# Performance work log

Measured on AMD Instinct MI355X. Metric: run time of the kernel, lower is better.

## Reference

```python
import math
import jax, jax.numpy as jnp
from jax import lax

D_MODEL = 1024
BATCH = 2
SEQ = 8192
DEPTH = 1
DEC_BATCH = 128
DEC_SEQ = 1
PAST_LEN = 2048

HEAD_DIM_A = 64
N_HEADS_A = 6
D_A = N_HEADS_A * HEAD_DIM_A
D_B = D_MODEL - D_A
N_HEADS_B = 4
HEAD_DIM_B = D_B // N_HEADS_B
DILATED_BRANCHES = ((128, 1), (512, 4), (2048, 16))
WINDOW_MAX = 2048
N_BUCKETS = 32
REL_MAX_DIST = 2048
CONV_W = 4
MLSTM_CHUNK = 128
D_FF = 4 * D_MODEL
N_GATES = 2 * N_HEADS_B
D_IN = 3 * D_A + 2 * D_B + N_GATES
SPLITS = [D_A, 2 * D_A, 3 * D_A, 3 * D_A + D_B, 3 * D_A + 2 * D_B]
EPS = 1e-6
NEG = -1e30


def rmsnorm(x, g):
    xf = x.astype(jnp.float32)
    y = xf * lax.rsqrt(jnp.mean(xf * xf, axis=-1, keepdims=True) + EPS)
    return (y * g.astype(jnp.float32)).astype(x.dtype)


def t5_bucket(dist):
    max_exact = N_BUCKETS // 2
    df = jnp.maximum(dist, 1).astype(jnp.float32)
    large = max_exact + (jnp.log(df / max_exact) / math.log(REL_MAX_DIST / max_exact)
                         * (N_BUCKETS - max_exact)).astype(jnp.int32)
    large = jnp.minimum(large, N_BUCKETS - 1)
    return jnp.where(dist < max_exact, dist, large)


def dilated_prompt(q, k, v, rel_bias, window, dil):
    B, S, H, E = q.shape
    nk = window // dil
    blk = nk
    unit = blk * dil
    s_pad = -(-S // unit) * unit
    nb = s_pad // unit
    padw = ((0, 0), (0, s_pad - S), (0, 0), (0, 0))

    def to_blocks(t):
        return jnp.pad(t, padw).reshape(B, nb, blk, dil, H, E)

    def with_prev(t):
        prev = jnp.pad(t, ((0, 0), (1, 0), (0, 0), (0, 0), (0, 0), (0, 0)))[:, :-1]
        return jnp.concatenate([prev, t], axis=2)

    qb = to_blocks(q)
    kc = with_prev(to_blocks(k))
    vc = with_prev(to_blocks(v))
    qi = jnp.arange(blk)[:, None]
    ki = jnp.arange(2 * blk)[None, :]
    j = qi + blk - ki
    band = (j >= 0) & (j <= nk)
    blk_idx = jnp.arange(nb)[:, None, None]
    mask = band[None] & (blk_idx * blk + ki[None] - blk >= 0)
    bias = rel_bias[t5_bucket(jnp.clip(j, 0, None) * dil)].astype(jnp.float32)
    bias = bias.transpose(2, 0, 1)
    scale = 1.0 / math.sqrt(E)
    s = jnp.einsum('bnqrhe,bnkrhe->bnrhqk', qb, kc).astype(jnp.float32) * scale + bias
    s = jnp.where(mask[None, :, None, None], s, NEG)
    lse = jax.nn.logsumexp(s, axis=-1)
    p = jnp.exp(s - lse[..., None]).astype(v.dtype)
    o = jnp.einsum('bnrhqk,bnkrhe->bnqrhe', p, vc).reshape(B, s_pad, H, E)[:, :S]
    lse = lse.transpose(0, 1, 4, 2, 3).reshape(B, s_pad, H)[:, :S]
    return o, lse


def dilated_step(q, k_all, v_all, rel_bias, window, dil):
    B, T, H, E = q.shape
    P = k_all.shape[1] - T
    nk = window // dil
    j = jnp.arange(nk + 1)
    idx = P + jnp.arange(T)[:, None] - j[None, :] * dil
    valid = idx >= 0
    idx = jnp.maximum(idx, 0)
    kg = k_all[:, idx]
    vg = v_all[:, idx]
    bias = rel_bias[t5_bucket(j * dil)].astype(jnp.float32).T
    scale = 1.0 / math.sqrt(E)
    s = jnp.einsum('bthe,btjhe->bthj', q, kg).astype(jnp.float32) * scale + bias
    s = jnp.where(valid[None, :, None, :], s, NEG)
    lse = jax.nn.logsumexp(s, axis=-1)
    p = jnp.exp(s - lse[..., None]).astype(v_all.dtype)
    o = jnp.einsum('bthj,btjhe->bthe', p, vg)
    return o, lse


def combine_branches(branches):
    o = jnp.stack([b[0] for b in branches])
    lse = jnp.stack([b[1] for b in branches])
    w = jax.nn.softmax(lse, axis=0).astype(o.dtype)
    return jnp.einsum('gbsh,gbshe->bshe', w, o)


def causal_conv(x, buf, w, b):
    S = x.shape[1]
    xp = jnp.concatenate([buf.astype(x.dtype), x], axis=1)
    y = b + sum(xp[:, i:i + S] * w[i] for i in range(CONV_W))
    return y, xp[:, -(CONV_W - 1):]


def mlstm_cell(q, k, v, i_pre, f_pre, C0, n0, m0):
    B, S, H, E = q.shape
    L = min(MLSTM_CHUNK, S)
    s_pad = -(-S // L) * L
    nc = s_pad // L
    pad = s_pad - S
    f32 = jnp.float32

    def chunks4(t):
        t = jnp.pad(t.astype(f32), ((0, 0), (0, pad), (0, 0), (0, 0)))
        return t.reshape(B, nc, L, H, E).transpose(1, 0, 3, 2, 4)

    def chunks3(t, fill):
        t = jnp.pad(t.astype(f32), ((0, 0), (0, pad), (0, 0)), constant_values=fill)
        return t.reshape(B, nc, L, H).transpose(1, 0, 3, 2)

    logf = jax.nn.log_sigmoid(f_pre.astype(f32))
    xs = (chunks4(q), chunks4(k), chunks4(v), chunks3(i_pre, NEG), chunks3(logf, 0.0))
    causal = jnp.tril(jnp.ones((L, L), dtype=bool))

    def step(carry, inp):
        C, n, m = carry
        qc, kc, vc, ic, fc = inp
        a = jnp.cumsum(fc, axis=-1)
        g = a + m[..., None]
        D = jnp.where(causal, a[..., :, None] - a[..., None, :] + ic[..., None, :], NEG)
        m_t = jnp.maximum(g, jnp.max(D, axis=-1))
        w_state = jnp.exp(g - m_t)
        A = jnp.einsum('bhte,bhse->bhts', qc, kc) * jnp.exp(D - m_t[..., None])
        num = (w_state[..., None] * jnp.einsum('bhvk,bhtk->bhtv', C, qc)
               + jnp.einsum('bhts,bhsv->bhtv', A, vc))
        den = w_state * jnp.einsum('bhk,bhtk->bht', n, qc) + jnp.sum(A, axis=-1)
        h = num / jnp.maximum(jnp.abs(den), jnp.exp(-m_t))[..., None]
        b_tot = a[..., -1]
        wl = b_tot[..., None] - a + ic
        m_new = jnp.maximum(b_tot + m, jnp.max(wl, axis=-1))
        wk = jnp.exp(wl - m_new[..., None])
        decay = jnp.exp(b_tot + m - m_new)
        C_new = decay[..., None, None] * C + jnp.einsum('bhs,bhsv,bhsk->bhvk', wk, vc, kc)
        n_new = decay[..., None] * n + jnp.einsum('bhs,bhsk->bhk', wk, kc)
        return (C_new, n_new, m_new), h

    (C, n, m), hs = lax.scan(step, (C0.astype(f32), n0.astype(f32), m0.astype(f32)), xs)
    h = hs.transpose(1, 0, 3, 2, 4).reshape(B, s_pad, H, E)[:, :S]
    return h, C, n, m


def hybrid_layer(x, win_k, win_v, conv_buf, C0, n0, m0, rel_bias,
                 norm1_g, w_in, gate_bias, conv_w, conv_b, wq_head, wk_head,
                 attn_out_g, mh_norm_g, skip, w_out, norm2_g, w_ff1, w_ff2):
    B, S, _ = x.shape
    h = rmsnorm(x, norm1_g)
    z = h @ w_in
    qa, ka, va, xb, ob, gates = jnp.split(z, SPLITS, axis=-1)
    qa = qa.reshape(B, S, N_HEADS_A, HEAD_DIM_A)
    ka = ka.reshape(B, S, N_HEADS_A, HEAD_DIM_A)
    va = va.reshape(B, S, N_HEADS_A, HEAD_DIM_A)

    if win_k is None:
        branches = [dilated_prompt(qa, ka, va, rel_bias, w, d) for (w, d) in DILATED_BRANCHES]
        P = min(WINDOW_MAX, S)
        new_k = ka[:, S - P:]
        new_v = va[:, S - P:]
    else:
        P = win_k.shape[1]
        k_all = jnp.concatenate([win_k.astype(ka.dtype), ka], axis=1)
        v_all = jnp.concatenate([win_v.astype(va.dtype), va], axis=1)
        branches = [dilated_step(qa, k_all, v_all, rel_bias, w, d) for (w, d) in DILATED_BRANCHES]
        new_k = k_all[:, -P:]
        new_v = v_all[:, -P:]
    out_a = rmsnorm(combine_branches(branches).reshape(B, S, D_A), attn_out_g)

    c, new_conv = causal_conv(xb, conv_buf, conv_w, conv_b)
    c_act = jax.nn.silu(c)
    c_h = c_act.reshape(B, S, N_HEADS_B, HEAD_DIM_B)
    qb = jnp.einsum('bshd,hde->bshe', c_h, wq_head)
    kb = jnp.einsum('bshd,hde->bshe', c_h, wk_head) * (1.0 / math.sqrt(HEAD_DIM_B))
    vb = xb.reshape(B, S, N_HEADS_B, HEAD_DIM_B)
    gates = gates + gate_bias
    i_pre, f_pre = gates[..., :N_HEADS_B], gates[..., N_HEADS_B:]
    hb, C, n, m = mlstm_cell(qb, kb, vb, i_pre, f_pre, C0, n0, m0)
    hb = hb * lax.rsqrt(jnp.mean(hb * hb, axis=-1, keepdims=True) + EPS)
    hb = hb.reshape(B, S, D_B) * mh_norm_g.astype(jnp.float32)
    out_b = jax.nn.sigmoid(ob) * (hb.astype(x.dtype) + skip * c_act)

    x = x + jnp.concatenate([out_a, out_b], axis=-1) @ w_out
    h2 = rmsnorm(x, norm2_g)
    x = x + jnp.square(jax.nn.relu(h2 @ w_ff1)) @ w_ff2
    return x, (new_k, new_v, new_conv, C, n, m)


def setup_inputs(seed: int = 0) -> dict:
    key = jax.random.key(seed)
    ks = jax.random.split(key, 32)
    nrm = jax.random.normal
    f32 = jnp.float32
    win_buf = min(WINDOW_MAX, PAST_LEN)
    gate_bias = jnp.concatenate([
        0.1 * nrm(ks[20], (DEPTH, N_HEADS_B), f32),
        jax.random.uniform(ks[21], (DEPTH, N_HEADS_B), f32, 3.0, 6.0)], axis=-1)
    return {
        "x_prompt": nrm(ks[0], (BATCH, SEQ, D_MODEL), f32),
        "x_sample": nrm(ks[1], (DEC_BATCH, DEC_SEQ, D_MODEL), f32),
        "cache_win_k": nrm(ks[2], (DEPTH, DEC_BATCH, win_buf, N_HEADS_A, HEAD_DIM_A), f32),
        "cache_win_v": nrm(ks[3], (DEPTH, DEC_BATCH, win_buf, N_HEADS_A, HEAD_DIM_A), f32),
        "state_conv": nrm(ks[4], (DEPTH, DEC_BATCH, CONV_W - 1, D_B), f32),
        "state_C": 0.1 * nrm(ks[5], (DEPTH, DEC_BATCH, N_HEADS_B, HEAD_DIM_B, HEAD_DIM_B), f32),
        "state_n": 0.5 * nrm(ks[6], (DEPTH, DEC_BATCH, N_HEADS_B, HEAD_DIM_B), f32),
        "state_m": nrm(ks[7], (DEPTH, DEC_BATCH, N_HEADS_B), f32),
        "rel_bias": 0.5 * nrm(ks[8], (N_BUCKETS, N_HEADS_A), f32),
        "norm1_g": 1.0 + 0.02 * nrm(ks[9], (DEPTH, D_MODEL), f32),
        "w_in": nrm(ks[10], (DEPTH, D_MODEL, D_IN), f32) * D_MODEL ** -0.5,
        "gate_bias": gate_bias,
        "conv_w": 0.5 * nrm(ks[11], (DEPTH, CONV_W, D_B), f32),
        "conv_b": 0.02 * nrm(ks[12], (DEPTH, D_B), f32),
        "wq_head": nrm(ks[13], (DEPTH, N_HEADS_B, HEAD_DIM_B, HEAD_DIM_B), f32) * HEAD_DIM_B ** -0.5,
        "wk_head": nrm(ks[14], (DEPTH, N_HEADS_B, HEAD_DIM_B, HEAD_DIM_B), f32) * HEAD_DIM_B ** -0.5,
        "attn_out_g": 1.0 + 0.02 * nrm(ks[15], (DEPTH, D_A), f32),
        "mh_norm_g": 1.0 + 0.02 * nrm(ks[16], (DEPTH, D_B), f32),
        "skip": 1.0 + 0.02 * nrm(ks[17], (DEPTH, D_B), f32),
        "w_out": nrm(ks[18], (DEPTH, D_MODEL, D_MODEL), f32) * D_MODEL ** -0.5,
        "norm2_g": 1.0 + 0.02 * nrm(ks[19], (DEPTH, D_MODEL), f32),
        "w_ff1": nrm(ks[22], (DEPTH, D_MODEL, D_FF), f32) * D_MODEL ** -0.5,
        "w_ff2": nrm(ks[23], (DEPTH, D_FF, D_MODEL), f32) * D_FF ** -0.5,
        "final_g": 1.0 + 0.02 * nrm(ks[24], (D_MODEL,), f32),
    }


def reference(x_prompt, x_sample, cache_win_k, cache_win_v, state_conv, state_C, state_n, state_m,
              rel_bias, norm1_g, w_in, gate_bias, conv_w, conv_b, wq_head, wk_head,
              attn_out_g, mh_norm_g, skip, w_out, norm2_g, w_ff1, w_ff2, final_g):
    xp, xs = x_prompt, x_sample
    Bp = x_prompt.shape[0]
    sts_p, sts_s = [], []
    for l in range(DEPTH):
        lp = (norm1_g[l], w_in[l], gate_bias[l], conv_w[l], conv_b[l], wq_head[l], wk_head[l],
              attn_out_g[l], mh_norm_g[l], skip[l], w_out[l], norm2_g[l], w_ff1[l], w_ff2[l])
        xp, st_p = hybrid_layer(
            xp, None, None,
            jnp.zeros((Bp, CONV_W - 1, D_B), xp.dtype),
            jnp.zeros((Bp, N_HEADS_B, HEAD_DIM_B, HEAD_DIM_B), jnp.float32),
            jnp.zeros((Bp, N_HEADS_B, HEAD_DIM_B), jnp.float32),
            jnp.zeros((Bp, N_HEADS_B), jnp.float32),
            rel_bias, *lp)
# ... rest of the reference not shown
```

## Files before the change

kernel.hip:

```cpp
#include <hip/hip_runtime.h>
#include <cstdio>
#include <cstdint>

constexpr int DM = 1024, SEQ = 8192, NBATCH = 2, MP = NBATCH * SEQ, NS = 128, MT = MP + NS, MPAD = 16640;
constexpr int DA = 384, DB = 640, HA = 6, HB = 4, EB = 160, DIN = 2440, ZP = 2560, DFF = 4096;
constexpr int ZQ = 0, ZK = 384, ZV = 768, ZX = 1152, ZO = 1792, ZG = 2432;
constexpr int PAST = 2048, NCH = 64, LCH = 128;
constexpr float EPS = 1e-6f;

namespace pg8 {
#define PG8_LAS __attribute__((address_space(3)))
typedef unsigned short bf16_t;
typedef short bf16x8 __attribute__((ext_vector_type(8)));
typedef float f32x4 __attribute__((ext_vector_type(4)));
typedef unsigned u32x4 __attribute__((ext_vector_type(4)));
constexpr int BM = 256, BK = 64, HALF = 128, HTB = HALF * BK * 2  , STAGE_BYTES = 8 * HTB, NXCD = 8, WGM = 8;

__host__ __device__ __forceinline__ int lds_byte(int r, int c) { const int st = (r >> 4) * 2 + (c >> 5), rr = r & 15, cc = c & 31, ob = rr * 64 + cc * 2; return st * 1024 + (ob ^ (((ob >> 9) & 1) << 5)); }
__host__ __device__ __forceinline__ void stage_rc(int b, int& R, int& C) { const int st = b / 1024, sb = b % 1024, swz = sb ^ (((sb >> 9) & 1) << 5); R = (st >> 1) * 16 + swz / 64; C = (st & 1) * 32 + (swz % 64) / 2; }
__host__ __device__ __forceinline__ int perm32(int rho) { const int n = rho >> 4, i = rho & 15; return 8 * (i >> 2) + 4 * n + (i & 3); }

struct Unit { int pm, pn; };
struct Gemm { const bf16_t* A; const bf16_t* Bt; int M, N, K; };

// ... 485 lines not shown
#pragma unroll
        for (int nt = 0; nt < 4; ++nt) { const int col = n0 + 16 * nt + 4 * fq; const f32x4 v = acc[nt] + *(const f32x4*)(xs + (size_t)r * DM + col);
            *(f32x4*)(X1 + (size_t)(MP + r) * DM + col) = v; v2u w; w.x = pk2(v[0], v[1]); w.y = pk2(v[2], v[3]); *(v2u*)(X1B + (size_t)(MP + r) * DM + col) = w;
            ss += (v[0] * v[0] + v[1] * v[1]) + (v[2] * v[2] + v[3] * v[3]); }
        ss += __shfl_xor(ss, 16); ss += __shfl_xor(ss, 32);
        if (fq == 0) SS[(size_t)(MP + r) * 16 + (n0 >> 6)] = ss; } };
struct SEpiFF1 { bf16* H; const float* SS;
    __device__ __forceinline__ void operator()(const f32x4 (&acc)[2], int r, int n0, int fq) const {
        const f32x4* sp = (const f32x4*)(SS + (size_t)(MP + r) * 16); const f32x4 s0 = sp[0], s1 = sp[1], s2 = sp[2], s3 = sp[3];
        const float tot = ((s0[0] + s0[1]) + (s0[2] + s0[3])) + ((s1[0] + s1[1]) + (s1[2] + s1[3])) + ((s2[0] + s2[1]) + (s2[2] + s2[3])) + ((s3[0] + s3[1]) + (s3[2] + s3[3]));
        const float rstd = 1.0f / sqrtf(tot * (1.0f / 1024.0f) + EPS);
#pragma unroll
        for (int nt = 0; nt < 2; ++nt) { const int col = n0 + 16 * nt + 4 * fq; float o[4];
#pragma unroll
            for (int e = 0; e < 4; ++e) { const float a = fmaxf(acc[nt][e] * rstd, 0.f); o[e] = a * a; }
            v2u w; w.x = pk2(o[0], o[1]); w.y = pk2(o[2], o[3]); *(v2u*)(H + (size_t)(MP + r) * DFF + col) = w; } } };
struct SEpiSlab { float* slab;
    __device__ __forceinline__ void operator()(const f32x4 (&acc)[2], int r, int n0, int fq) const {
#pragma unroll
        for (int nt = 0; nt < 2; ++nt) { const int col = n0 + 16 * nt + 4 * fq; *(f32x4*)(slab + (size_t)r * DM + col) = acc[nt]; } } };

__device__ __forceinline__ void p0_transpose_item(const float* W, int K, int N, int Npad, const float* gain, bf16* WT, LAS float* scr, int item, int lane) {
    const int nblk = Npad / 32, kb = item / nblk, nb = item % nblk, k0 = 64 * kb, n0 = 32 * nb;
    const int nn = n0 + (lane & 31);
#pragma unroll
    for (int i = 0; i < 32; ++i) { const int kk = 2 * i + (lane >> 5); float w = nn < N ? W[(size_t)(k0 + kk) * N + nn] : 0.f; if (gain) w *= gain[k0 + kk]; scr[kk * 33 + (lane & 31)] = w; }
    LDS_WAIT(); CFENCE();
    const int c = lane & 7;
#pragma unroll
    for (int j = 0; j < 4; ++j) { const int n = (lane >> 3) + 8 * j; const LAS float* s = scr + (8 * c) * 33 + n;
        v4u o; o.x = pk2(s[0 * 33], s[1 * 33]); o.y = pk2(s[2 * 33], s[3 * 33]); o.z = pk2(s[4 * 33], s[5 * 33]); o.w = pk2(s[6 * 33], s[7 * 33]);
        *(GAS v4u*)(WT + (size_t)(n0 + n) * K + k0 + 8 * c) = o; }
    LDS_WAIT(); CFENCE();
}
__device__ __forceinline__ void p0_prologue(Frame& F) {
    LAS float* scr = (LAS float*)(F.lds + F.wave * 16384);
    const int gw = F.vcu * NWAVES + F.wave, NGW = F.G * NWAVES;
    const int gt = F.vcu * 512 + F.tid, NT = F.G * 512;
    REP(1) {
    constexpr int I_IN = 16 * 80, I_OUT = 16 * 32, I_1 = 16 * 128, I_2 = 64 * 32, NITEMS = I_IN + I_OUT + I_1 + I_2;
    for (int it = gw; it < NITEMS; it += NGW) {
        int r = it;
        if (r < I_IN) { p0_transpose_item(F.in[I_WIN], DM, DIN, ZP, F.in[I_N1G], F.WIN, scr, r, F.lane); continue; } r -= I_IN;
        if (r < I_OUT) { p0_transpose_item(F.in[I_WOUT], DM, DM, DM, nullptr, F.WOUT, scr, r, F.lane); continue; } r -= I_OUT;
        if (r < I_1) { p0_transpose_item(F.in[I_W1], DM, DFF, DFF, F.in[I_N2G], F.W1, scr, r, F.lane); continue; } r -= I_1;
        p0_transpose_item(F.in[I_W2], DFF, DM, DM, nullptr, F.W2, scr, r, F.lane);
    }
    for (int idx = gt; idx < 2 * 102400; idx += NT) { const int mat = idx / 102400, r = idx % 102400, h = r / 25600, e = (r % 25600) / 160, d = r % 160;
        const float s = (mat ? F.in[I_WK] : F.in[I_WQ])[h * 25600 + d * 160 + e] * (mat ? 0.07905694150420949f : 1.0f);
        (mat ? F.WK : F.WQ)[h * 25600 + e * 160 + d] = (bf16)(pk2(s, 0.f) & 0xffffu); }
    for (int m0 = gw; m0 < MT; m0 += 2 * NGW) {
        const int m1 = m0 + NGW; const bool has1 = m1 < MT; const int m1c = has1 ? m1 : m0;
        const float* x0 = m0 < MP ? F.in[I_XP] + (size_t)m0 * DM : F.in[I_XS] + (size_t)(m0 - MP) * DM;
        const float* x1 = m1c < MP ? F.in[I_XP] + (size_t)m1c * DM : F.in[I_XS] + (size_t)(m1c - MP) * DM;
        const GAS f32x4* xr0 = (const GAS f32x4*)x0 + F.lane; const GAS f32x4* xr1 = (const GAS f32x4*)x1 + F.lane;
        f32x4 v[4], u[4]; float s0 = 0.f, s1 = 0.f;
#pragma unroll
        for (int j = 0; j < 4; ++j) { v[j] = xr0[64 * j]; u[j] = xr1[64 * j]; }
#pragma unroll
        for (int j = 0; j < 4; ++j) { s0 += (v[j].x * v[j].x + v[j].y * v[j].y) + (v[j].z * v[j].z + v[j].w * v[j].w); s1 += (u[j].x * u[j].x + u[j].y * u[j].y) + (u[j].z * u[j].z + u[j].w * u[j].w); }
        const float r0 = 1.0f / sqrtf(wave_sum(s0) * (1.f / DM) + EPS), r1 = 1.0f / sqrtf(wave_sum(s1) * (1.f / DM) + EPS);
        GAS unsigned long long* o0 = (GAS unsigned long long*)(F.XN + (size_t)m0 * DM) + F.lane; GAS unsigned long long* o1 = (GAS unsigned long long*)(F.XN + (size_t)m1c * DM) + F.lane;
#pragma unroll
        for (int j = 0; j < 4; ++j) o0[64 * j] = (unsigned long long)pk2(v[j].x * r0, v[j].y * r0) | ((unsigned long long)pk2(v[j].z * r0, v[j].w * r0) << 32);
        if (has1) {
#pragma unroll
            for (int j = 0; j < 4; ++j) o1[64 * j] = (unsigned long long)pk2(u[j].x * r1, u[j].y * r1) | ((unsigned long long)pk2(u[j].z * r1, u[j].w * r1) << 32); }
    }
    for (int idx = gt; idx < NS * 2 * DB; idx += NT) { const int b = idx / (2 * DB), rr = (idx % (2 * DB)) / DB, ch = idx % DB;
        F.out[O_SCONV + (size_t)b * 3 * DB + rr * DB + ch] = F.in[I_SCONV][(size_t)b * 3 * DB + (rr + 1) * DB + ch]; }
    }
}

__device__ __forceinline__ int t5_bucket(int dist) {
    if (dist < 16) return dist;
    const int large = 16 + (int)(logf((float)dist / 16.0f) / 4.852030263919617f * 16.0f);
    return large < 31 ? large : 31;
}
__device__ __forceinline__ void build_bias_table(Frame& F, LAS float* bt) {
    for (int idx = F.tid; idx < 18 * 132; idx += 512) { const int gh = idx / 132, j = idx % 132, g = gh / 6, h = gh % 6;
        bt[idx] = j <= 128 ? F.in[I_RELB][t5_bucket(j << (2 * g)) * 6 + h] : 0.f; }
}
constexpr int VPITCH = 72;
constexpr int P2_BIAS_OFF = 0, P2_VT_OFF = 18 * 132 * 4, P2_VT_WAVE = 32 * VPITCH * 2;
__device__ __forceinline__ void attn_prompt_item(Frame& F, int item, LAS bf16* vl, const LAS float* biasT) {
    const int lane = F.lane, r32 = lane & 31, hi = lane >> 5;
    const int g = item / 3072, rem = item - g * 3072, bh = rem >> 8, tile = rem & 255, b = bh / 6, h = bh - b * 6;
    const int sh = 2 * g, nper = 256 >> sh, r = tile / nper, n = tile & (nper - 1);
    const bf16* Zb = F.Z + (size_t)b * SEQ * ZP;
    const int tq = ((32 * n + r32) << sh) + r;
    bf16x8 qf[4];
    { const bf16* qrow = Zb + (size_t)tq * ZP + ZQ + h * 64 + 8 * hi;
#pragma unroll
      for (int kk = 0; kk < 4; ++kk) qf[kk] = *(const bf16x8*)(qrow + 16 * kk); }
    f32x16 o0, o1;
#pragma unroll
    for (int i = 0; i < 16; ++i) { o0[i] = 0.f; o1[i] = 0.f; }
    float mrun = -1e30f, lrun = 0.f;
    const LAS float* bt = biasT + (g * 6 + h) * 132;
    const LAS bf16* trb = vl + (4 * hi + ((lane & 15) >> 2)) * VPITCH + 16 * ((lane >> 4) & 1) + 4 * (lane & 3);
    int kt = n < 4 ? 4 - n : 0;
    bf16x8 kf[4]; v4u vr[4];
#define AP_LOAD(kf_, vr_, kt_) do { const int uk0_ = 32 * n - 128 + 32 * (kt_); \
        const bf16* krow_ = Zb + (size_t)(((uk0_ + r32) << sh) + r) * ZP + ZK + h * 64 + 8 * hi; \
        _Pragma("unroll") for (int kk = 0; kk < 4; ++kk) kf_[kk] = *(const bf16x8*)(krow_ + 16 * kk); \
        const v4u* vrow_ = (const v4u*)(Zb + (size_t)(((uk0_ + (lane >> 1)) << sh) + r) * ZP + ZV + h * 64 + (lane & 1) * 32); \
        _Pragma("unroll") for (int kk = 0; kk < 4; ++kk) vr_[kk] = vrow_[kk]; } while (0)
    AP_LOAD(kf, vr, kt);
    for (; kt < 5; ++kt) {
        bf16x8 kn[4]; v4u vn[4];
        const bool more = kt < 4;
        if (more) AP_LOAD(kn, vn, kt + 1);
        { LAS v4u* dst = (LAS v4u*)(vl + (lane >> 1) * VPITCH + (lane & 1) * 32); dst[0] = vr[0]; dst[1] = vr[1]; dst[2] = vr[2]; dst[3] = vr[3]; }
        f32x16 st;
#pragma unroll
        for (int i = 0; i < 16; ++i) st[i] = 0.f;
#pragma unroll
        for (int kk = 0; kk < 4; ++kk) st = MFMA32(kf[kk], qf[kk], st);
        const int jb = r32 + 128 - 32 * kt;
        float mt = -1e30f;
#pragma unroll
        for (int i = 0; i < 16; ++i) { const int j = jb - crow(i, hi); const bool ok = (j >= 0) && (j <= 128); const int jc = j < 0 ? 0 : (j > 128 ? 128 : j);
            const float s = ok ? st[i] * 0.125f + bt[jc] : -1e30f; st[i] = s; mt = fmaxf(mt, s); }
        mt = fmaxf(mt, __shfl_xor(mt, 32));
        const float mnew = fmaxf(mrun, mt), alpha = __expf(mrun - mnew);
        float ps = 0.f;
#pragma unroll
        for (int i = 0; i < 16; ++i) { const float p = __expf(st[i] - mnew); st[i] = p; ps += p; }
        ps += __shfl_xor(ps, 32);
        lrun = lrun * alpha + ps; mrun = mnew;
#pragma unroll
        for (int i = 0; i < 16; ++i) { o0[i] *= alpha; o1[i] *= alpha; }
        v4u p0, p1;
        p0.x = pk2(st[0], st[1]); p0.y = pk2(st[2], st[3]); p0.z = pk2(st[4], st[5]); p0.w = pk2(st[6], st[7]);
        p1.x = pk2(st[8], st[9]); p1.y = pk2(st[10], st[11]); p1.z = pk2(st[12], st[13]); p1.w = pk2(st[14], st[15]);
        const bf16x8 pb0 = __builtin_bit_cast(bf16x8, p0), pb1 = __builtin_bit_cast(bf16x8, p1);
        LDS_WAIT(); CFENCE();
        { const bf16x8 a00 = cat8(tr_read(trb), tr_read(trb + 8 * VPITCH));
          const bf16x8 a01 = cat8(tr_read(trb + 16 * VPITCH), tr_read(trb + 24 * VPITCH));
          const bf16x8 a10 = cat8(tr_read(trb + 32), tr_read(trb + 8 * VPITCH + 32));
          const bf16x8 a11 = cat8(tr_read(trb + 16 * VPITCH + 32), tr_read(trb + 24 * VPITCH + 32));
          o0 = MFMA32(a00, pb0, o0); o0 = MFMA32(a01, pb1, o0);
          o1 = MFMA32(a10, pb0, o1); o1 = MFMA32(a11, pb1, o1); }
        LDS_WAIT(); CFENCE();
        if (more) {
#pragma unroll
            for (int kk = 0; kk < 4; ++kk) { kf[kk] = kn[kk]; vr[kk] = vn[kk]; } }
    }
#undef AP_LOAD
    const float inv = 1.0f / lrun, lse = mrun + logf(lrun);
    const size_t orow = (size_t)g * MP + (size_t)b * SEQ + tq;
    bf16* op = F.AO + orow * DA + h * 64 + 4 * hi;
#pragma unroll
    for (int k = 0; k < 4; ++k) { v2u w; w.x = pk2(o0[4 * k] * inv, o0[4 * k + 1] * inv); w.y = pk2(o0[4 * k + 2] * inv, o0[4 * k + 3] * inv); *(v2u*)(op + 8 * k) = w;
                                  v2u w2; w2.x = pk2(o1[4 * k] * inv, o1[4 * k + 1] * inv); w2.y = pk2(o1[4 * k + 2] * inv, o1[4 * k + 3] * inv); *(v2u*)(op + 32 + 8 * k) = w2; }
    if (hi == 0) F.LSE[orow * 6 + h] = lse;
}

__device__ __forceinline__ void attn_sample_item(Frame& F, int b, const LAS float* biasT, LAS float* obuf  ) {
    const int lane = F.lane, sub = lane >> 4, d4 = lane & 15, h = F.wave;
    const bf16* zrow = F.Z + (size_t)(MP + b) * ZP;
    __syncthreads();
    if (h < 6) {
        f32x4 q; { const v2u w = *(const v2u*)(zrow + ZQ + h * 64 + 4 * d4); q = (f32x4){bflo(w.x), bfhi(w.x), bflo(w.y), bfhi(w.y)}; }
        f32x4 kn, vn; { const v2u w = *(const v2u*)(zrow + ZK + h * 64 + 4 * d4); kn = (f32x4){bflo(w.x), bfhi(w.x), bflo(w.y), bfhi(w.y)};
                        const v2u w2 = *(const v2u*)(zrow + ZV + h * 64 + 4 * d4); vn = (f32x4){bflo(w2.x), bfhi(w2.x), bflo(w2.y), bfhi(w2.y)}; }
        if (sub == 0) { *(f32x4*)(F.out + O_SWK + ((size_t)b * 2048 + 2047) * DA + h * 64 + 4 * d4) = kn; *(f32x4*)(F.out + O_SWV + ((size_t)b * 2048 + 2047) * DA + h * 64 + 4 * d4) = vn; }
        const float* ck = F.in[I_CK] + (size_t)b * 2048 * DA + h * 64 + 4 * d4; const float* cv = F.in[I_CV] + (size_t)b * 2048 * DA + h * 64 + 4 * d4;
        float m = -1e30f, l = 0.f; f32x4 o = {0.f, 0.f, 0.f, 0.f};
        for (int it0 = 0; it0 < 97; it0 += 8) {
            f32x4 kb[8], vb[8];
#pragma unroll
            for (int u = 0; u < 8; ++u) { const int idx = 4 * (it0 + u) + sub; const int ic = idx < 387 ? idx : 386; const int g = ic / 129, j = ic - g * 129;
                const int row = j ? 2048 - (j << (2 * g)) : 2047; kb[u] = *(const f32x4*)(ck + (size_t)row * DA); vb[u] = *(const f32x4*)(cv + (size_t)row * DA); }
#pragma unroll
            for (int u = 0; u < 8; ++u) { const int idx = 4 * (it0 + u) + sub; const bool ok = idx < 387; const int ic = ok ? idx : 386; const int g = ic / 129, j = ic - g * 129;
                const f32x4 kk = j ? kb[u] : kn, vv = j ? vb[u] : vn;
                float s = (q[0] * kk[0] + q[1] * kk[1]) + (q[2] * kk[2] + q[3] * kk[3]);
                s += __shfl_xor(s, 1); s += __shfl_xor(s, 2); s += __shfl_xor(s, 4); s += __shfl_xor(s, 8);
                s = ok ? s * 0.125f + biasT[(g * 6 + h) * 132 + j] : -1e30f;
                const float mn = fmaxf(m, s), al = __expf(m - mn), p = ok ? __expf(s - mn) : 0.f;
                l = l * al + p; o = o * al + vv * p; m = mn; }
        }
        float M = fmaxf(m, __shfl_xor(m, 16)); M = fmaxf(M, __shfl_xor(M, 32));
        const float sc = __expf(m - M); l *= sc; o = o * sc;
        l += __shfl_xor(l, 16); l += __shfl_xor(l, 32);
#pragma unroll
        for (int e = 0; e < 4; ++e) { o[e] += __shfl_xor(o[e], 16); o[e] += __shfl_xor(o[e], 32); }
        if (sub == 0) { const float inv = 1.0f / l; *(LAS f32x4*)(obuf + h * 64 + 4 * d4) = o * inv; }
    }
    __syncthreads();
    if (F.tid < 384) {
        float ss = 0.f;
#pragma unroll
        for (int k = 0; k < 6; ++k) { const float v = obuf[k * 64 + lane]; ss += v * v; }
        ss = wave_sum(ss);
        const float rstd = 1.0f / sqrtf(ss * (1.0f / 384.0f) + EPS);
        const int c = F.tid;
        F.CAT[(size_t)(MP + b) * DM + c] = (bf16)(pk2(obuf[c] * rstd * F.in[I_AOG][c], 0.f) & 0xffffu);
    }
}

__device__ __forceinline__ void mlstm_sample_item(Frame& F, int item, LAS float* sb  ) {
    const int b = item >> 2, h = item & 3, tid = F.tid, lane = F.lane;
    LAS float* cact = sb; LAS float* vv = sb + 160; LAS float* qv = sb + 320; LAS float* kv = sb + 480; LAS float* hv = sb + 640; LAS float* red = sb + 800;
    const bf16* zrow = F.Z + (size_t)(MP + b) * ZP;
    __syncthreads();
    if (tid < 160) { const int ch = h * 160 + tid; const float x3 = bf2f(zrow[ZX + ch]);
        const float* sc = F.in[I_SCONV] + (size_t)b * 3 * DB + ch; const float* cw = F.in[I_CW] + ch;
        const float c = F.in[I_CB][ch] + cw[0] * sc[0] + cw[DB] * sc[DB] + cw[2 * DB] * sc[2 * DB] + cw[3 * DB] * x3;
        cact[tid] = siluf(c); vv[tid] = x3; F.out[O_SCONV + (size_t)b * 3 * DB + 2 * DB + ch] = x3; }
    __syncthreads();
    if (tid < 320) { const int e = tid % 160, mat = tid / 160; const v4u* W = (const v4u*)((mat ? F.WK : F.WQ) + (size_t)h * 25600 + e * 160);
        v4u wv[20];
#pragma unroll
        for (int c8 = 0; c8 < 20; ++c8) wv[c8] = W[c8];
        float s = 0.f;
#pragma unroll
        for (int c8 = 0; c8 < 20; ++c8) { const LAS float* ca = cact + 8 * c8;
            s += (ca[0] * bflo(wv[c8].x) + ca[1] * bfhi(wv[c8].x)) + (ca[2] * bflo(wv[c8].y) + ca[3] * bfhi(wv[c8].y)) + (ca[4] * bflo(wv[c8].z) + ca[5] * bfhi(wv[c8].z)) + (ca[6] * bflo(wv[c8].w) + ca[7] * bfhi(wv[c8].w)); }
        if (mat) kv[e] = s; else qv[e] = s; }
    __syncthreads();
    const float gi = F.Gt[(size_t)(MP + b) * 8 + h] + F.in[I_GB][h], gf = F.Gt[(size_t)(MP + b) * 8 + 4 + h] + F.in[I_GB][4 + h];
    const float a = log_sigmoid(gf), m0 = F.in[I_SM][b * 4 + h];
    const float mt = fmaxf(a + m0, gi), wst = expf(a + m0 - mt), wkk = expf(gi - mt);
    const float* nst = F.in[I_SN] + (size_t)(b * 4 + h) * 160;
    float qk = 0.f, nq = 0.f;
    for (int e = lane; e < 160; e += 64) { qk += qv[e] * kv[e]; nq += nst[e] * qv[e]; }
    qk = wave_sum(qk); nq = wave_sum(nq);
    const float A = qk * wkk, den = wst * nq + A, denom = fmaxf(fabsf(den), expf(-mt));
    const float* Cst = F.in[I_SC] + (size_t)(b * 4 + h) * 25600; float* Cout = F.out + O_SC + (size_t)(b * 4 + h) * 25600;
    {
        const int gl = lane >> 3, jl = lane & 7;
        f32x4 c4[3][5];
#pragma unroll
        for (int p = 0; p < 3; ++p) { const int rl = p * 8 + gl; const bool ok = rl < 20; const int v = F.wave * 20 + (ok ? rl : 0);
#pragma unroll
            for (int i = 0; i < 5; ++i) c4[p][i] = __builtin_nontemporal_load((const f32x4*)(Cst + v * 160) + jl + 8 * i); }
#pragma unroll
        for (int p = 0; p < 3; ++p) { const int rl = p * 8 + gl; const bool ok = rl < 20; const int v = F.wave * 20 + (ok ? rl : 0);
            const float wv = wkk * vv[v]; float dot = 0.f;
#pragma unroll
            for (int i = 0; i < 5; ++i) { const f32x4 q4 = *(const LAS f32x4*)(qv + 4 * (jl + 8 * i)), k4 = *(const LAS f32x4*)(kv + 4 * (jl + 8 * i));
                dot += (c4[p][i][0] * q4[0] + c4[p][i][1] * q4[1]) + (c4[p][i][2] * q4[2] + c4[p][i][3] * q4[3]);
                const f32x4 cn = c4[p][i] * wst + k4 * wv;
                if (ok) __builtin_nontemporal_store(cn, (f32x4*)(Cout + v * 160) + jl + 8 * i); }
            dot += __shfl_xor(dot, 1); dot += __shfl_xor(dot, 2); dot += __shfl_xor(dot, 4);
            if (ok && jl == 0) hv[v] = (wst * dot + A * vv[v]) / denom; }
    }
    __syncthreads();
    if (tid < 160) F.out[O_SN + (size_t)(b * 4 + h) * 160 + tid] = wst * nst[tid] + wkk * kv[tid];
    if (tid == 0) F.out[O_SM + b * 4 + h] = mt;
    float ss = 0.f;
    for (int e = lane; e < 160; e += 64) ss += hv[e] * hv[e];
    ss = wave_sum(ss);
    const float rs = 1.0f / sqrtf(ss * (1.0f / 160.0f) + EPS);
    if (tid < 160) { const int ch = h * 160 + tid; const float hb = hv[tid] * rs * F.in[I_MHG][ch]; const float ob = bf2f(zrow[ZO + ch]);
        const float o = sigmoidf(ob) * (hb + F.in[I_SKIP][ch] * cact[tid]);
        F.CAT[(size_t)(MP + b) * DM + DA + ch] = (bf16)(pk2(o, 0.f) & 0xffffu); }
// ... 225 lines not shown
        const float rstd = 1.0f / sqrtf(ss * (1.0f / 384.0f) + EPS);
#pragma unroll
        for (int h = 0; h < 6; ++h) F.CAT[(size_t)row * DM + h * 64 + lane] = (bf16)(pk2(o[h] * rstd * F.in[I_AOG][h * 64 + lane], 0.f) & 0xffffu); }
}
__device__ __forceinline__ void final_norm_row(Frame& F, int m) {
    float* row = m < MP ? F.out + O_YP + (size_t)m * DM : F.out + O_YS + (size_t)(m - MP) * DM;
    f32x4* xr = (f32x4*)row + F.lane; const f32x4* gr = (const f32x4*)F.in[I_FG] + F.lane;
    f32x4 v[4]; float s = 0.f;
    if (m < MP) {
#pragma unroll
        for (int j = 0; j < 4; ++j) v[j] = xr[64 * j];
    } else {
        const f32x4* x1 = (const f32x4*)(F.X1 + (size_t)m * DM) + F.lane;
#pragma unroll
        for (int j = 0; j < 4; ++j) v[j] = x1[64 * j];
#pragma unroll
        for (int ks = 0; ks < 8; ++ks) { const f32x4* sl = (const f32x4*)(F.SLAB + ((size_t)ks * NS + (m - MP)) * DM) + F.lane;
#pragma unroll
            for (int j = 0; j < 4; ++j) v[j] = v[j] + sl[64 * j]; }
    }
#pragma unroll
    for (int j = 0; j < 4; ++j) s += (v[j].x * v[j].x + v[j].y * v[j].y) + (v[j].z * v[j].z + v[j].w * v[j].w);
    const float rstd = 1.0f / sqrtf(wave_sum(s) * (1.f / DM) + EPS);
#pragma unroll
    for (int j = 0; j < 4; ++j) xr[64 * j] = v[j] * rstd * gr[64 * j];
}

struct Args { const float* in[24]; float* out; unsigned char* ws; int ph_lo, ph_hi, li, pad; };
__global__ void __launch_bounds__(NWAVES * 64, 2) mega_fwd(Args args) {
    extern __shared__ __attribute__((aligned(16))) unsigned char lds[];
    Frame F;
    F.lds = (LAS unsigned char*)lds;
    F.MISC = (volatile LAS unsigned*)(F.lds + MISC_OFF);
    F.tid = threadIdx.x; F.lane = F.tid & 63; F.wave = __builtin_amdgcn_readfirstlane(F.tid >> 6);
    F.G = gridDim.x; { const int bx = blockIdx.x; F.vcu = (F.G % 8 == 0) ? (bx % 8) * (F.G / 8) + bx / 8 : bx; }
    unsigned char* ws = args.ws; F.ws = ws; F.out = args.out;
#pragma unroll
    for (int i = 0; i < 24; ++i) F.in[i] = args.in[i];
    F.ctl = (gu32*)(ws + WS_CTL);
    F.WIN = (bf16*)(ws + WS_WIN); F.WOUT = (bf16*)(ws + WS_WOUT); F.W1 = (bf16*)(ws + WS_W1); F.W2 = (bf16*)(ws + WS_W2); F.WQ = (bf16*)(ws + WS_WQ); F.WK = (bf16*)(ws + WS_WK);
    F.XN = (bf16*)(ws + WS_XN); F.Z = (bf16*)(ws + WS_Z); F.AO = (bf16*)(ws + WS_AO); F.CS = (bf16*)(ws + WS_CS); F.CAT = (bf16*)(ws + WS_CAT); F.X1B = (bf16*)(ws + WS_X1B); F.HFF = (bf16*)(ws + WS_HFF); F.QB = (bf16*)(ws + WS_QB); F.KB = (bf16*)(ws + WS_KB); F.CAB = (bf16*)(ws + WS_CAB);
    F.Gt = (float*)(ws + WS_G); F.SS1 = (float*)(ws + WS_SS1); F.SS2 = (float*)(ws + WS_SS2); F.ML = (float*)(ws + WS_ML); F.BT = (float*)(ws + WS_BT); F.MS = (float*)(ws + WS_MS);
    F.LSE = (float*)(ws + WS_LSE); F.DC = (float*)(ws + WS_DC); F.X1 = (float*)(ws + WS_X1); F.SLAB = (float*)(ws + WS_SLAB);
    for (int u = F.tid; u < (LDS_BYTES - LDSCTL_OFF) / 4; u += NWAVES * 64) ((LAS unsigned*)(F.lds + LDSCTL_OFF))[u] = 0u;
    __syncthreads();
    XcdBarrier bar; bar.bar = (unsigned*)(F.ctl + CW_BAR); bar.x = 0; bar.st = nullptr;
    if (N_LAUNCHES != PER_PHASE) bar = xcd_barrier_post((unsigned*)(F.ctl + CW_BAR), F.MISC + 8);
#define GRID_BAR() do { if (N_LAUNCHES != PER_PHASE) { if (STEAL) xcd_barrier_steal(bar, F); else xcd_barrier(bar); } } while (0)
    int& F_tid_ref = F.tid; int& F_lane_ref = F.lane;
    const int lo = args.ph_lo, hi = args.ph_hi;
#define IN(k) (lo <= (k) && (k) < hi)
#define BOTH(k) (IN(k) && IN((k) + 1))
    const int gw = F.vcu * NWAVES + F.wave, NGW = F.G * NWAVES;

    if (IN(0)) PH(0) { p0_prologue(F); if (BOTH(0)) GRID_BAR(); }

    if (IN(1)) PH(1) {
        const int xl = (int)blockIdx.x & 7, slot = (int)blockIdx.x >> 3;
        constexpr int P1_SLOTS = 27;
        if (slot < P1_SLOTS) {
            pg8::Gemm g{F.XN, F.WIN, MP, ZP, DM}; pg8::StaticOrder S; S.init(MP, ZP, 8 * P1_SLOTS, slot * 8 + xl);
            pg8::EpiZ E{F.Z, F.Gt};
            REP(3) pg8::gemm_phase<pg8::EpiZ, pg8::StaticOrder, true, true>(F.lds, g, S, E);
        } else {
            const int cw = (slot - P1_SLOTS) * 8 + xl;
            SEpiZ SE{F.Z, F.Gt};
            for (int u = cw; u < 80; u += 8 * (32 - P1_SLOTS)) small_gemm<2, SEpiZ>(F, F.XN + (size_t)MP * DM, F.WIN, DM, 0, DM, 32 * u, SE);
        }
        if (BOTH(1)) GRID_BAR();
    }

    if (IN(2)) PH(2) {
        __syncthreads();
        LAS float* biasT = (LAS float*)(F.lds + P2_BIAS_OFF);
        build_bias_table(F, biasT);
        __syncthreads();
        { const int gt = F.vcu * 512 + F.tid, NT = F.G * 512;
          for (int idx = gt; idx < NBATCH * 2048 * (2 * DA / 8); idx += NT) { const int cg = idx % 96, rr = idx / 96, b = rr / 2048, t = rr % 2048;
              const v4u w = *(const v4u*)(F.Z + ((size_t)b * SEQ + (SEQ - 2048) + t) * ZP + ZK + cg * 8);
              const int col = cg * 8; float* dst = col < DA ? F.out + O_PWK + ((size_t)b * 2048 + t) * DA + col : F.out + O_PWV + ((size_t)b * 2048 + t) * DA + (col - DA);
              *(f32x4*)dst = (f32x4){bflo(w.x), bfhi(w.x), bflo(w.y), bfhi(w.y)}; *(f32x4*)(dst + 4) = (f32x4){bflo(w.z), bfhi(w.z), bflo(w.w), bfhi(w.w)}; }
          for (int idx = gt; idx < NBATCH * 3 * DB; idx += NT) { const int b = idx / (3 * DB), rr = (idx % (3 * DB)) / DB, ch = idx % DB;
              F.out[O_PCONV + idx] = bf2f(F.Z[((size_t)b * SEQ + (SEQ - 3) + rr) * ZP + ZX + ch]); } }
        { LAS float* obuf = (LAS float*)(F.lds + P2_VT_OFF);
          REP(4) for (int b = F.vcu; b < NS; b += F.G) attn_sample_item(F, b, biasT, obuf); }
        __syncthreads();
        { LAS bf16* vl = (LAS bf16*)(F.lds + P2_VT_OFF + F.wave * P2_VT_WAVE);
          const bool light = F.vcu < NS; const int nit = light ? 3 : 6, base = light ? gw * 3 : 3072 + (gw - NS * NWAVES) * 6;
          REP(5) for (int j = 0; j < nit; ++j) attn_prompt_item(F, base + j, vl, biasT); }
        __syncthreads();
        { LAS float* sb = (LAS float*)(F.lds);
          REP(6) for (int it = F.vcu; it < NS * HB; it += F.G) mlstm_sample_item(F, it, sb); }
        __syncthreads();
        REP(7) for (int it = F.vcu; it < 512; it += F.G) mlstm_stageA_item(F, it);
        if (BOTH(2)) GRID_BAR();
    }

    if (IN(3)) PH(3) { if (F.vcu < 16) { SEpiX1 SE{F.in[I_XS], F.X1, F.X1B, F.SS1}; small_gemm<4, SEpiX1>(F, F.CAT + (size_t)MP * DM, F.WOUT, DM, 0, DM, 64 * F.vcu, SE); }
        else { REP(8) mlstm_scan(F, F.vcu - 16, F.G - 16); }
        if (BOTH(3)) GRID_BAR(); }

    if (IN(4)) PH(4) {
        REP(9) { bool flip = false; for (int it = F.vcu; it < 512; it += F.G) { mlstm_stageC_item(F, it, flip); flip = !flip; } }
        if (F.vcu < 128) { SEpiFF1 SE{F.HFF, F.SS1}; small_gemm<2, SEpiFF1>(F, F.X1B + (size_t)MP * DM, F.W1, DM, 0, DM, 32 * F.vcu, SE); }
        else { const int w2 = gw - 128 * NWAVES; REP(10) for (int m = 2 * w2; m < MP; m += 2 * 128 * NWAVES) attn_combine_rows2(F, m, m + 1); }
        if (BOTH(4)) GRID_BAR();
    }

    if (IN(5)) PH(5) {
        __syncthreads();
        pg8::Gemm g{F.CAT, F.WOUT, MP, DM, DM}; pg8::StaticOrder S; S.init(MP, DM, F.G, (int)blockIdx.x);
        pg8::EpiX1 E{F.in[I_XP], F.in[I_XS], F.X1, F.X1B, F.SS1};
        REP(11) pg8::gemm_phase<pg8::EpiX1, pg8::StaticOrder, true, true>(F.lds, g, S, E);
        { const int u = F.vcu & 31, ks = F.vcu >> 5; if (ks < 8) { SEpiSlab SE{F.SLAB + (size_t)ks * NS * DM}; small_gemm<2, SEpiSlab>(F, F.HFF + (size_t)MP * DFF, F.W2, DFF, 512 * ks, 512 * ks + 512, 32 * u, SE); } }
        if (BOTH(5)) GRID_BAR();
    }
    if (IN(6)) PH(6) {
        const int xl = (int)blockIdx.x & 7, slot = (int)blockIdx.x >> 3;
        constexpr int P6_SLOTS = 26;
        if (slot < P6_SLOTS) {
            pg8::Gemm g{F.X1B, F.W1, MP, DFF, DM}; pg8::StaticOrder S; S.init(MP, DFF, 8 * P6_SLOTS, slot * 8 + xl);
            pg8::EpiFF1 E{F.HFF, F.SS1};
            pg8::gemm_phase<pg8::EpiFF1, pg8::StaticOrder, true, true>(F.lds, g, S, E);
        }
        if (BOTH(6)) GRID_BAR();
    }
    if (IN(7)) PH(7) {
        pg8::Gemm g{F.HFF, F.W2, MP, DM, DFF}; pg8::StaticOrder S; S.init(MP, DM, F.G, (int)blockIdx.x);
        pg8::EpiX2 E{F.X1, F.out + O_YP, F.out + O_YS, F.SS2};
        REP(13) pg8::gemm_phase<pg8::EpiX2, pg8::StaticOrder, true, true>(F.lds, g, S, E);
        if (BOTH(7)) GRID_BAR();
    }
    if (IN(8)) { REP(14) for (int m = gw; m < MT; m += NGW) final_norm_row(F, m); REP(15) copy_drain(F); }
#undef IN
#undef BOTH
}

extern "C" void kernel_launch(void* const* d_in, const int* in_sizes, int n_in, void* d_out, int out_size, void* d_ws, size_t ws_size, hipStream_t stream) {
    static int grid = 0;
    if (grid == 0) {
        if (n_in != 24 || (size_t)out_size != O_END || ws_size < WS_END) { fprintf(stderr, "kernel_launch: unexpected sizes n_in %d out %d ws %zu\n", n_in, out_size, ws_size); grid = -1; return; }
        int dev = 0, cus = 0, per_cu = 0;
        if (hipGetDevice(&dev) != hipSuccess || hipDeviceGetAttribute(&cus, hipDeviceAttributeMultiprocessorCount, dev) != hipSuccess) { grid = -1; return; }
        if (hipFuncSetAttribute((const void*)mega_fwd, hipFuncAttributeMaxDynamicSharedMemorySize, LDS_BYTES) != hipSuccess) { fprintf(stderr, "kernel_launch: hipFuncSetAttribute failed\n"); grid = -1; return; }
        if (hipOccupancyMaxActiveBlocksPerMultiprocessor(&per_cu, (const void*)mega_fwd, NWAVES * 64, LDS_BYTES) != hipSuccess || per_cu < 1) { fprintf(stderr, "kernel_launch: occupancy query says %d blocks per CU\n", per_cu); (void)hipGetLastError(); grid = -1; return; }
        grid = cus;
    }
    if (grid < 0) return;
    (void)hipMemsetAsync((char*)d_ws + WS_CTL, 0, CTL_ZERO_BYTES, stream);
    Args a{};
    for (int i = 0; i < 24; ++i) a.in[i] = (const float*)d_in[i];
    a.out = (float*)d_out; a.ws = (unsigned char*)d_ws;
    if (N_LAUNCHES == PER_PHASE) {
        for (int li = 0; li < PER_PHASE; ++li) { a.ph_lo = li; a.ph_hi = li + 1; a.li = li; hipLaunchKernelGGL(mega_fwd, dim3(grid), dim3(NWAVES * 64), LDS_BYTES, stream, a); }
    } else {
        a.ph_lo = 0; a.ph_hi = PER_PHASE; a.li = 0;
        hipLaunchKernelGGL(mega_fwd, dim3(grid), dim3(NWAVES * 64), LDS_BYTES, stream, a);
    }
}
```

Baseline: 954.0 us.

## Share K/V tiles across waves in workgroup LDS for prompt attention

Prompt attention items become workgroup-level: the 8 waves each handle an adjacent query tile and cooperatively stage a 384-row K/V window in LDS once, replacing per-wave global loads of overlapping K/V tiles. Each wave then reads K fragments and transposed V from the shared buffer, removing the redundant global traffic from neighbouring tiles reading the same keys. The cost is two workgroup barriers per item and a larger LDS footprint. Separately, the sample-attention cache loop is unrolled 16 deep instead of 8 for more memory-level parallelism, which raises register pressure.

```diff
diff --git a/kernel.hip b/kernel.hip
--- a/kernel.hip
+++ b/kernel.hip
@@ -591,46 +591,49 @@
         bt[idx] = j <= 128 ? F.in[I_RELB][t5_bucket(j << (2 * g)) * 6 + h] : 0.f; }
 }
 constexpr int VPITCH = 72;
-constexpr int P2_BIAS_OFF = 0, P2_VT_OFF = 18 * 132 * 4, P2_VT_WAVE = 32 * VPITCH * 2;
-__device__ __forceinline__ void attn_prompt_item(Frame& F, int item, LAS bf16* vl, const LAS float* biasT) {
-    const int lane = F.lane, r32 = lane & 31, hi = lane >> 5;
-    const int g = item / 3072, rem = item - g * 3072, bh = rem >> 8, tile = rem & 255, b = bh / 6, h = bh - b * 6;
-    const int sh = 2 * g, nper = 256 >> sh, r = tile / nper, n = tile & (nper - 1);
+constexpr int P2_BIAS_OFF = 0, P2_KL_OFF = 18 * 132 * 4, P2_VL_OFF = P2_KL_OFF + 384 * VPITCH * 2, P2_SA_OFF = P2_KL_OFF;
+static_assert(P2_VL_OFF + 384 * VPITCH * 2 <= RING_BYTES, "attention LDS");
+__device__ __forceinline__ void attn_prompt_wgitem(Frame& F, int wi, const LAS float* biasT) {
+    int lane = F.lane; asm volatile("" : "+v"(lane));
+    const int r32 = lane & 31, hi = lane >> 5, tid = lane + 64 * F.wave;
+    const int g = wi / 384, rem = wi - g * 384, bh = rem >> 5, grp = rem & 31, b = bh / 6, h = bh - b * 6;
+    const int sh = 2 * g, nper = 256 >> sh, tile0 = grp * 8, r = tile0 / nper, n0 = tile0 & (nper - 1), n = n0 + F.wave;
     const bf16* Zb = F.Z + (size_t)b * SEQ * ZP;
+    LAS bf16* KL = (LAS bf16*)(F.lds + P2_KL_OFF); LAS bf16* VL = (LAS bf16*)(F.lds + P2_VL_OFF);
     const int tq = ((32 * n + r32) << sh) + r;
     bf16x8 qf[4];
     { const bf16* qrow = Zb + (size_t)tq * ZP + ZQ + h * 64 + 8 * hi;
 #pragma unroll
       for (int kk = 0; kk < 4; ++kk) qf[kk] = *(const bf16x8*)(qrow + 16 * kk); }
+    __syncthreads();
+    {
+        v4u pc[12];
+#pragma unroll
+        for (int j = 0; j < 12; ++j) { const int p = tid + 512 * j, arr = p >= 3072, pp = p - arr * 3072, row = pp >> 3, c8 = pp & 7, uk = 32 * n0 - 128 + row;
+            pc[j] = uk >= 0 ? *(const v4u*)(Zb + (size_t)((uk << sh) + r) * ZP + (arr ? ZV : ZK) + h * 64 + c8 * 8) : (v4u){0u, 0u, 0u, 0u}; }
+#pragma unroll
+        for (int j = 0; j < 12; ++j) { const int p = tid + 512 * j, arr = p >= 3072, pp = p - arr * 3072, row = pp >> 3, c8 = pp & 7;
+            *(LAS v4u*)((arr ? VL : KL) + row * VPITCH + c8 * 8) = pc[j]; }
+    }
+    __syncthreads();
     f32x16 o0, o1;
 #pragma unroll
     for (int i = 0; i < 16; ++i) { o0[i] = 0.f; o1[i] = 0.f; }
     float mrun = -1e30f, lrun = 0.f;
     const LAS float* bt = biasT + (g * 6 + h) * 132;
-    const LAS bf16* trb = vl + (4 * hi + ((lane & 15) >> 2)) * VPITCH + 16 * ((lane >> 4) & 1) + 4 * (lane & 3);
-    int kt = n < 4 ? 4 - n : 0;
-    bf16x8 kf[4]; v4u vr[4];
-#define AP_LOAD(kf_, vr_, kt_) do { const int uk0_ = 32 * n - 128 + 32 * (kt_); \
-        const bf16* krow_ = Zb + (size_t)(((uk0_ + r32) << sh) + r) * ZP + ZK + h * 64 + 8 * hi; \
-        _Pragma("unroll") for (int kk = 0; kk < 4; ++kk) kf_[kk] = *(const bf16x8*)(krow_ + 16 * kk); \
-        const v4u* vrow_ = (const v4u*)(Zb + (size_t)(((uk0_ + (lane >> 1)) << sh) + r) * ZP + ZV + h * 64 + (lane & 1) * 32); \
-        _Pragma("unroll") for (int kk = 0; kk < 4; ++kk) vr_[kk] = vrow_[kk]; } while (0)
-    AP_LOAD(kf, vr, kt);
-    for (; kt < 5; ++kt) {
-        bf16x8 kn[4]; v4u vn[4];
-        const bool more = kt < 4;
-        if (more) AP_LOAD(kn, vn, kt + 1);
-        { LAS v4u* dst = (LAS v4u*)(vl + (lane >> 1) * VPITCH + (lane & 1) * 32); dst[0] = vr[0]; dst[1] = vr[1]; dst[2] = vr[2]; dst[3] = vr[3]; }
+    for (int kt = n < 4 ? 4 - n : 0; kt < 5; ++kt) {
+        const int tj = F.wave + kt;
+        const LAS bf16* kp = KL + (32 * tj + r32) * VPITCH + 8 * hi;
         f32x16 st;
 #pragma unroll
         for (int i = 0; i < 16; ++i) st[i] = 0.f;
 #pragma unroll
-        for (int kk = 0; kk < 4; ++kk) st = MFMA32(kf[kk], qf[kk], st);
+        for (int kk = 0; kk < 4; ++kk) st = MFMA32(*(const LAS bf16x8*)(kp + 16 * kk), qf[kk], st);
         const int jb = r32 + 128 - 32 * kt;
         float mt = -1e30f;
 #pragma unroll
         for (int i = 0; i < 16; ++i) { const int j = jb - crow(i, hi); const bool ok = (j >= 0) && (j <= 128); const int jc = j < 0 ? 0 : (j > 128 ? 128 : j);
-            const float s = ok ? st[i] * 0.125f + bt[jc] : -1e30f; st[i] = s; mt = fmaxf(mt, s); }
+            const float sc = ok ? st[i] * 0.125f + bt[jc] : -1e30f; st[i] = sc; mt = fmaxf(mt, sc); }
         mt = fmaxf(mt, __shfl_xor(mt, 32));
         const float mnew = fmaxf(mrun, mt), alpha = __expf(mrun - mnew);
         float ps = 0.f;
@@ -644,19 +647,14 @@
         p0.x = pk2(st[0], st[1]); p0.y = pk2(st[2], st[3]); p0.z = pk2(st[4], st[5]); p0.w = pk2(st[6], st[7]);
         p1.x = pk2(st[8], st[9]); p1.y = pk2(st[10], st[11]); p1.z = pk2(st[12], st[13]); p1.w = pk2(st[14], st[15]);
         const bf16x8 pb0 = __builtin_bit_cast(bf16x8, p0), pb1 = __builtin_bit_cast(bf16x8, p1);
-        LDS_WAIT(); CFENCE();
-        { const bf16x8 a00 = cat8(tr_read(trb), tr_read(trb + 8 * VPITCH));
-          const bf16x8 a01 = cat8(tr_read(trb + 16 * VPITCH), tr_read(trb + 24 * VPITCH));
-          const bf16x8 a10 = cat8(tr_read(trb + 32), tr_read(trb + 8 * VPITCH + 32));
-          const bf16x8 a11 = cat8(tr_read(trb + 16 * VPITCH + 32), tr_read(trb + 24 * VPITCH + 32));
-          o0 = MFMA32(a00, pb0, o0); o0 = MFMA32(a01, pb1, o0);
-          o1 = MFMA32(a10, pb0, o1); o1 = MFMA32(a11, pb1, o1); }
-        LDS_WAIT(); CFENCE();
-        if (more) {
-#pragma unroll
-            for (int kk = 0; kk < 4; ++kk) { kf[kk] = kn[kk]; vr[kk] = vn[kk]; } }
-    }
-#undef AP_LOAD
+        const LAS bf16* trb = VL + (32 * tj + 4 * hi + ((lane & 15) >> 2)) * VPITCH + 16 * ((lane >> 4) & 1) + 4 * (lane & 3);
+        const bf16x8 a00 = cat8(tr_read(trb), tr_read(trb + 8 * VPITCH));
+        const bf16x8 a01 = cat8(tr_read(trb + 16 * VPITCH), tr_read(trb + 24 * VPITCH));
+        const bf16x8 a10 = cat8(tr_read(trb + 32), tr_read(trb + 8 * VPITCH + 32));
+        const bf16x8 a11 = cat8(tr_read(trb + 16 * VPITCH + 32), tr_read(trb + 24 * VPITCH + 32));
+        o0 = MFMA32(a00, pb0, o0); o0 = MFMA32(a01, pb1, o0);
+        o1 = MFMA32(a10, pb0, o1); o1 = MFMA32(a11, pb1, o1);
+    }
     const float inv = 1.0f / lrun, lse = mrun + logf(lrun);
     const size_t orow = (size_t)g * MP + (size_t)b * SEQ + tq;
     bf16* op = F.AO + orow * DA + h * 64 + 4 * hi;
@@ -677,13 +675,13 @@
         if (sub == 0) { *(f32x4*)(F.out + O_SWK + ((size_t)b * 2048 + 2047) * DA + h * 64 + 4 * d4) = kn; *(f32x4*)(F.out + O_SWV + ((size_t)b * 2048 + 2047) * DA + h * 64 + 4 * d4) = vn; }
         const float* ck = F.in[I_CK] + (size_t)b * 2048 * DA + h * 64 + 4 * d4; const float* cv = F.in[I_CV] + (size_t)b * 2048 * DA + h * 64 + 4 * d4;
         float m = -1e30f, l = 0.f; f32x4 o = {0.f, 0.f, 0.f, 0.f};
-        for (int it0 = 0; it0 < 97; it0 += 8) {
-            f32x4 kb[8], vb[8];
-#pragma unroll
-            for (int u = 0; u < 8; ++u) { const int idx = 4 * (it0 + u) + sub; const int ic = idx < 387 ? idx : 386; const int g = ic / 129, j = ic - g * 129;
+        for (int it0 = 0; it0 < 97; it0 += 16) {
+            f32x4 kb[16], vb[16];
+#pragma unroll
+            for (int u = 0; u < 16; ++u) { const int idx = 4 * (it0 + u) + sub; const int ic = idx < 387 ? idx : 386; const int g = ic / 129, j = ic - g * 129;
                 const int row = j ? 2048 - (j << (2 * g)) : 2047; kb[u] = *(const f32x4*)(ck + (size_t)row * DA); vb[u] = *(const f32x4*)(cv + (size_t)row * DA); }
 #pragma unroll
-            for (int u = 0; u < 8; ++u) { const int idx = 4 * (it0 + u) + sub; const bool ok = idx < 387; const int ic = ok ? idx : 386; const int g = ic / 129, j = ic - g * 129;
+            for (int u = 0; u < 16; ++u) { const int idx = 4 * (it0 + u) + sub; const bool ok = idx < 387; const int ic = ok ? idx : 386; const int g = ic / 129, j = ic - g * 129;
                 const f32x4 kk = j ? kb[u] : kn, vv = j ? vb[u] : vn;
                 float s = (q[0] * kk[0] + q[1] * kk[1]) + (q[2] * kk[2] + q[3] * kk[3]);
                 s += __shfl_xor(s, 1); s += __shfl_xor(s, 2); s += __shfl_xor(s, 4); s += __shfl_xor(s, 8);
@@ -1075,12 +1073,11 @@
               *(f32x4*)dst = (f32x4){bflo(w.x), bfhi(w.x), bflo(w.y), bfhi(w.y)}; *(f32x4*)(dst + 4) = (f32x4){bflo(w.z), bfhi(w.z), bflo(w.w), bfhi(w.w)}; }
           for (int idx = gt; idx < NBATCH * 3 * DB; idx += NT) { const int b = idx / (3 * DB), rr = (idx % (3 * DB)) / DB, ch = idx % DB;
               F.out[O_PCONV + idx] = bf2f(F.Z[((size_t)b * SEQ + (SEQ - 3) + rr) * ZP + ZX + ch]); } }
-        { LAS float* obuf = (LAS float*)(F.lds + P2_VT_OFF);
+        { LAS float* obuf = (LAS float*)(F.lds + P2_SA_OFF);
           REP(4) for (int b = F.vcu; b < NS; b += F.G) attn_sample_item(F, b, biasT, obuf); }
         __syncthreads();
-        { LAS bf16* vl = (LAS bf16*)(F.lds + P2_VT_OFF + F.wave * P2_VT_WAVE);
-          const bool light = F.vcu < NS; const int nit = light ? 3 : 6, base = light ? gw * 3 : 3072 + (gw - NS * NWAVES) * 6;
-          REP(5) for (int j = 0; j < nit; ++j) attn_prompt_item(F, base + j, vl, biasT); }
+        { const bool light = F.vcu < NS; const int nit = light ? 3 : 6, base = light ? F.vcu * 3 : 3 * NS + (F.vcu - NS) * 6;
+          REP(5) for (int j = 0; j < nit; ++j) attn_prompt_wgitem(F, base + j, biasT); }
         __syncthreads();
         { LAS float* sb = (LAS float*)(F.lds);
           REP(6) for (int it = F.vcu; it < NS * HB; it += F.G) mlstm_sample_item(F, it, sb); }
```

Result: faster. 932.1 us (-2.3%).
